# Performance work log

Measured on AMD Instinct MI355X. Metric: run time of the kernel, lower is better.

The kernel has to match this reference:

```python
"""Hybrid streaming-encoder trunk: DEPTH Hymba-style parallel-head-group layers.

Each layer (pre-RMSNorm before every sub-layer, plain residual adds):
  h += 0.5 * SwiGLU_1(rmsnorm(h))                      # macaron half-step FFN
  u  = rmsnorm(h); p = u @ w_in                         # ONE combined input projection
  y  = concat[ RWKV7_group(p[:, :, :RWKV_COLS]),        # RWKV-7 time mixing, 16 heads x 64
               FoX_group(p[:, :, RWKV_COLS:]) ]         # forgetting attention, 8 heads x 128
  h += y @ w_out                                        # ONE output projection
  h += 0.5 * SwiGLU_2(rmsnorm(h))                      # macaron half-step FFN
16 learned meta tokens are prepended before layer 0 and dropped after the final RMSNorm.
Both mixers are frame-causal (a frame reads only itself and earlier frames).

Inputs: x (BATCH, SEQ, D_MODEL) float32; per-layer parameters stacked on a leading
DEPTH axis; meta_tokens (N_META, D_MODEL); final_norm (D_MODEL,).
Output: (BATCH, SEQ, D_MODEL).
"""
import jax, jax.numpy as jnp
from jax import lax

D_MODEL = 2048
BATCH = 8
SEQ = 4096
DEPTH = 4

N_META = 16
D_MIX = D_MODEL
RWKV_WIDTH = D_MIX // 2
RWKV_HEAD = 64
RWKV_HEADS = RWKV_WIDTH // RWKV_HEAD
FOX_WIDTH = D_MIX - RWKV_WIDTH
FOX_HEAD = 128
FOX_HEADS = FOX_WIDTH // FOX_HEAD
W_LORA = 64
A_LORA = 64
G_LORA = 160
RWKV_COLS = 3 * RWKV_WIDTH + W_LORA + A_LORA + G_LORA
FOX_COLS = 3 * FOX_WIDTH + FOX_HEADS
D_IN = RWKV_COLS + FOX_COLS
D_FF = ((8 * D_MODEL // 3 + 255) // 256) * 256
Q_BLOCK = 128
NORM_EPS = 1e-6
LNX_EPS = 64e-5
L2_EPS = 1e-12
NEG_INF = -1e30


def rmsnorm(x, g):
    xf = x.astype(jnp.float32)
    y = xf * lax.rsqrt(jnp.mean(xf * xf, axis=-1, keepdims=True) + NORM_EPS)
    return (y * g.astype(jnp.float32)).astype(x.dtype)


def swiglu_ffn(x, w_gu, w_down):
    gate, up = jnp.split(x @ w_gu, 2, axis=-1)
    return (jax.nn.silu(gate) * up) @ w_down


def token_shift(p, mu):
    prev = jnp.pad(p, ((0, 0), (1, 0), (0, 0)))[:, :-1]
    return p + (prev - p) * mu


def rwkv7_scan(r, w, k, v, a, b):
    """All (B, L, H, N) float32. State S (B, H, N_value, N_key):
    S_t = S_{t-1} (diag(w_t) + a_t b_t^T) + v_t k_t^T ;  y_t = S_t r_t."""
    B, L, H, N = r.shape

    def step(S, inp):
        r_t, w_t, k_t, v_t, a_t, b_t = inp
        sa = jnp.einsum('bhvk,bhk->bhv', S, a_t)
        S = (S * w_t[:, :, None, :] + sa[..., None] * b_t[:, :, None, :]
             + v_t[..., None] * k_t[:, :, None, :])
        return S, jnp.einsum('bhvk,bhk->bhv', S, r_t)

    xs = tuple(jnp.swapaxes(t, 0, 1) for t in (r, w, k, v, a, b))
    S0 = jnp.zeros((B, H, N, N), jnp.float32)
    _, ys = lax.scan(step, S0, xs)
    return jnp.swapaxes(ys, 0, 1)


def rwkv7_group(p, mu, w0, w_up, a0, a_up, g_up, k_k, k_a, r_k, lnx_w, lnx_b):
    """RWKV-7 time mixing. p: (B, L, RWKV_COLS) -> (B, L, RWKV_WIDTH)."""
    B, L, _ = p.shape
    pf = token_shift(p.astype(jnp.float32), mu)
    c1 = RWKV_WIDTH
    c2, c3 = 2 * c1, 3 * c1
    c4 = c3 + W_LORA
    c5 = c4 + A_LORA
    r, k, v = pf[..., :c1], pf[..., c1:c2], pf[..., c2:c3]
    wd, ad, gd = pf[..., c3:c4], pf[..., c4:c5], pf[..., c5:]
    w_log = -jax.nn.softplus(-(w0 + jnp.tanh(wd) @ w_up)) - 0.5
    decay = jnp.exp(-jnp.exp(w_log))
    a = jax.nn.sigmoid(a0 + ad @ a_up)
    g = jax.nn.sigmoid(gd) @ g_up

    def heads(t):
        return t.reshape(B, L, RWKV_HEADS, RWKV_HEAD)

    kk = heads(k * k_k)
    kk = kk / jnp.maximum(jnp.sqrt(jnp.sum(kk * kk, axis=-1, keepdims=True)), L2_EPS)
    k = k * (1.0 + (a - 1.0) * k_a)
    rh, kh, vh, ah = heads(r), heads(k), heads(v), heads(a)
    y = rwkv7_scan(rh, heads(decay), kh, vh, -kk, kk * ah)
    mean = jnp.mean(y, axis=-1, keepdims=True)
    var = jnp.mean(jnp.square(y - mean), axis=-1, keepdims=True)
    y = ((y - mean) * lax.rsqrt(var + LNX_EPS)).reshape(B, L, RWKV_WIDTH) * lnx_w + lnx_b
    bonus = jnp.sum(rh * kh * r_k, axis=-1, keepdims=True) * vh
    out = (y + bonus.reshape(B, L, RWKV_WIDTH)) * g
    return out.astype(p.dtype)


def fox_group(p, b_f, out_gain):
    """Forgetting attention. p: (B, L, FOX_COLS) -> (B, L, FOX_WIDTH).
    logit[t, s] = q_t.k_s / sqrt(d) + sum_{s<j<=t} log f_j,  s <= t."""
    B, L, _ = p.shape
    W = FOX_WIDTH

    def heads(t):
        return jnp.transpose(t.reshape(B, L, FOX_HEADS, FOX_HEAD), (0, 2, 1, 3))

    q, k, v = heads(p[..., :W]), heads(p[..., W:2 * W]), heads(p[..., 2 * W:3 * W])
    log_f = jax.nn.log_sigmoid((p[..., 3 * W:] + b_f).astype(jnp.float32))
    c = jnp.transpose(jnp.cumsum(log_f, axis=1), (0, 2, 1))
    n_blocks = -(-L // Q_BLOCK)
    Lp = n_blocks * Q_BLOCK
    pad4 = ((0, 0), (0, 0), (0, Lp - L), (0, 0))
    q, k, v = [jnp.pad(t, pad4) for t in (q, k, v)]
    c = jnp.pad(c, ((0, 0), (0, 0), (0, Lp - L)))
    pos = jnp.arange(Lp)
    scale = FOX_HEAD ** -0.5
    outs = []
    for i in range(n_blocks):
        q0, q1 = i * Q_BLOCK, (i + 1) * Q_BLOCK
        s = jnp.einsum('bhqd,bhkd->bhqk', q[:, :, q0:q1], k[:, :, :q1]).astype(jnp.float32) * scale
        s = s + c[:, :, q0:q1, None] - c[:, :, None, :q1]
        mask = pos[None, :q1] <= pos[q0:q1, None]
        pr = jax.nn.softmax(jnp.where(mask, s, NEG_INF), axis=-1)
        outs.append(jnp.einsum('bhqk,bhkd->bhqd', pr.astype(v.dtype), v[:, :, :q1]))
    o = jnp.concatenate(outs, axis=2)[:, :, :L]
    o = jnp.transpose(o, (0, 2, 1, 3)).reshape(B, L, W)
    return rmsnorm(o, out_gain)


def setup_inputs(seed: int = 0) -> dict:
    key = jax.random.key(seed)
    ks = jax.random.split(key, 26)
    f32 = jnp.float32

    def nrm(k, shape, s):
        return jax.random.normal(k, shape, f32) * s

    def gain(k, shape):
        return 1.0 + 0.02 * jax.random.normal(k, shape, f32)

    return {
        "x": nrm(ks[0], (BATCH, SEQ, D_MODEL), 1.0),
        "meta_tokens": nrm(ks[1], (N_META, D_MODEL), 1.0),
        "ffn1_norm": gain(ks[2], (DEPTH, D_MODEL)),
        "ffn1_w_gu": nrm(ks[3], (DEPTH, D_MODEL, 2 * D_FF), D_MODEL ** -0.5),
        "ffn1_w_down": nrm(ks[4], (DEPTH, D_FF, D_MODEL), D_FF ** -0.5),
        "mix_norm": gain(ks[5], (DEPTH, D_MODEL)),
        "w_in": nrm(ks[6], (DEPTH, D_MODEL, D_IN), D_MODEL ** -0.5),
        "rwkv_mu": jax.random.uniform(ks[7], (DEPTH, RWKV_COLS), f32),
        "rwkv_w0": jax.random.uniform(ks[8], (DEPTH, RWKV_WIDTH), f32, -2.5, 0.5),
        "rwkv_w_up": nrm(ks[9], (DEPTH, W_LORA, RWKV_WIDTH), 0.5 * W_LORA ** -0.5),
        "rwkv_a0": nrm(ks[10], (DEPTH, RWKV_WIDTH), 0.1),
        "rwkv_a_up": nrm(ks[11], (DEPTH, A_LORA, RWKV_WIDTH), 0.5 * A_LORA ** -0.5),
        "rwkv_g_up": nrm(ks[12], (DEPTH, G_LORA, RWKV_WIDTH), G_LORA ** -0.5),
        "rwkv_k_k": 0.85 + nrm(ks[13], (DEPTH, RWKV_WIDTH), 0.05),
        "rwkv_k_a": 1.0 + nrm(ks[14], (DEPTH, RWKV_WIDTH), 0.05),
        "rwkv_r_k": nrm(ks[15], (DEPTH, RWKV_HEADS, RWKV_HEAD), 0.1),
        "rwkv_lnx_w": gain(ks[16], (DEPTH, RWKV_WIDTH)),
        "rwkv_lnx_b": nrm(ks[17], (DEPTH, RWKV_WIDTH), 0.02),
        "fox_b_f": jax.random.uniform(ks[18], (DEPTH, FOX_HEADS), f32, 1.0, 5.0),
        "fox_out_norm": gain(ks[19], (DEPTH, FOX_WIDTH)),
        "w_out": nrm(ks[20], (DEPTH, D_MIX, D_MODEL), D_MIX ** -0.5),
        "ffn2_norm": gain(ks[21], (DEPTH, D_MODEL)),
        "ffn2_w_gu": nrm(ks[22], (DEPTH, D_MODEL, 2 * D_FF), D_MODEL ** -0.5),
        "ffn2_w_down": nrm(ks[23], (DEPTH, D_FF, D_MODEL), D_FF ** -0.5),
        "final_norm": gain(ks[24], (D_MODEL,)),
    }


def reference(x, meta_tokens, ffn1_norm, ffn1_w_gu, ffn1_w_down, mix_norm, w_in,
              rwkv_mu, rwkv_w0, rwkv_w_up, rwkv_a0, rwkv_a_up, rwkv_g_up, rwkv_k_k,
              rwkv_k_a, rwkv_r_k, rwkv_lnx_w, rwkv_lnx_b, fox_b_f, fox_out_norm, w_out,
              ffn2_norm, ffn2_w_gu, ffn2_w_down, final_norm):
    B = x.shape[0]
    meta = jnp.broadcast_to(meta_tokens.astype(x.dtype)[None], (B, N_META, D_MODEL))
    h = jnp.concatenate([meta, x], axis=1)
    for l in range(DEPTH):
        h = h + 0.5 * swiglu_ffn(rmsnorm(h, ffn1_norm[l]), ffn1_w_gu[l], ffn1_w_down[l])
        p = rmsnorm(h, mix_norm[l]) @ w_in[l]
        y_rwkv = rwkv7_group(p[..., :RWKV_COLS], rwkv_mu[l], rwkv_w0[l], rwkv_w_up[l],
                             rwkv_a0[l], rwkv_a_up[l], rwkv_g_up[l], rwkv_k_k[l],
                             rwkv_k_a[l], rwkv_r_k[l], rwkv_lnx_w[l], rwkv_lnx_b[l])
        y_fox = fox_group(p[..., RWKV_COLS:], fox_b_f[l], fox_out_norm[l])
        h = h + jnp.concatenate([y_rwkv, y_fox], axis=-1) @ w_out[l]
        h = h + 0.5 * swiglu_ffn(rmsnorm(h, ffn2_norm[l]), ffn2_w_gu[l], ffn2_w_down[l])
    return rmsnorm(h, final_norm)[:, N_META:]
```

## Files before the change

### kernel.hip

```cpp
#include <hip/hip_runtime.h>
#include <hip/hip_bf16.h>
#include <cstdio>
#include <cstdint>

#define LAS __attribute__((address_space(3)))
namespace cfg {
constexpr int DM = 2048, NBATCH = 8, SEQ = 4096, NMETA = 16, DEPTH = 4;
constexpr int MMAIN = NBATCH * SEQ;
constexpr int MROWS = MMAIN + 256;
constexpr int DFF = 5632, NGU = 2 * DFF;
constexpr int RW = 1024, RH = 64, RNH = 16;
constexpr int FW = 1024, FH = 128, FNH = 8;
constexpr int RWKV_COLS = 3360, DIN = 6440;
constexpr int NIN = 6656;
constexpr int PRW = 3072, PSW = 512, QKVW = 3072;
constexpr int SEQP = 4160;
constexpr float NORM_EPS = 1e-6f, LNX_EPS = 64e-5f;
constexpr int NSS = 13;
constexpr size_t al256(size_t x) { return (x + 255) & ~(size_t)255; }
constexpr size_t WS_CTL = 0;
constexpr size_t CTL_BYTES = 65536;
constexpr size_t WS_SS = WS_CTL + CTL_BYTES;
constexpr size_t SS_BYTES = al256((size_t)NSS * 8 * MROWS * 4);
constexpr size_t ZERO_BYTES = CTL_BYTES + SS_BYTES;
constexpr size_t WS_SSM = WS_SS + SS_BYTES;
constexpr size_t SSM_BYTES = (size_t)NSS * 2048 * 4;
constexpr size_t WS_HMETA = WS_SSM + SSM_BYTES;
constexpr size_t WS_HB = WS_HMETA + (size_t)256 * DM * 4;
constexpr size_t WS_Y = WS_HB + (size_t)MROWS * DM * 2;
constexpr size_t WS_OVL = WS_Y + (size_t)MROWS * DM * 2;
constexpr size_t WS_ACT = WS_OVL;
constexpr size_t WS_PR = WS_OVL;
constexpr size_t WS_PS = WS_PR + (size_t)MROWS * PRW * 2;
constexpr size_t WS_QKV = WS_PS + (size_t)MROWS * PSW * 4;
constexpr size_t OVL_A = (size_t)MROWS * DFF * 2, OVL_B = (size_t)MROWS * PRW * 2 + (size_t)MROWS * PSW * 4 + (size_t)NBATCH * SEQP * QKVW * 2;
constexpr size_t WS_W = WS_OVL + al256(OVL_A > OVL_B ? OVL_A : OVL_B);
constexpr size_t W_GU = (size_t)NGU * DM * 2, W_D = (size_t)DM * DFF * 2, W_IN = (size_t)NIN * DM * 2, W_OUT = (size_t)DM * DM * 2;
constexpr size_t WO_GU1 = 0, WO_D1 = WO_GU1 + W_GU, WO_IN = WO_D1 + W_D, WO_OUT = WO_IN + W_IN, WO_GU2 = WO_OUT + W_OUT, WO_D2 = WO_GU2 + W_GU, W_LAYER = WO_D2 + W_D;
constexpr size_t WS_END = WS_W + (size_t)DEPTH * W_LAYER;
constexpr int LDS_BYTES = 147456;
constexpr int LDS_BARW = LDS_BYTES - 16;
}
__device__ __forceinline__ int ltid() { int t = (int)threadIdx.x; asm volatile("" : "+v"(t)); return t; }
__device__ __forceinline__ int lbid() { int t = (int)blockIdx.x; asm volatile("" : "+s"(t)); return t; }
__device__ __forceinline__ int lzero() { int t = 0; asm volatile("" : "+v"(t)); return t; }
namespace pg8 {
#define PG8_LAS __attribute__((address_space(3)))
typedef unsigned short bf16_t;
typedef short bf16x8 __attribute__((ext_vector_type(8)));
typedef float f32x4 __attribute__((ext_vector_type(4)));
typedef unsigned u32x4 __attribute__((ext_vector_type(4)));
constexpr int BM = 256, BK = 64, HALF = 128, HTB = HALF * BK * 2  , STAGE_BYTES = 8 * HTB, NXCD = 8, WGM = 8;

__host__ __device__ __forceinline__ int lds_byte(int r, int c) { const int st = (r >> 4) * 2 + (c >> 5), rr = r & 15, cc = c & 31, ob = rr * 64 + cc * 2; return st * 1024 + (ob ^ (((ob >> 9) & 1) << 5)); }
__host__ __device__ __forceinline__ void stage_rc(int b, int& R, int& C) { const int st = b / 1024, sb = b % 1024, swz = sb ^ (((sb >> 9) & 1) << 5); R = (st >> 1) * 16 + swz / 64; C = (st & 1) * 32 + (swz % 64) / 2; }
__host__ __device__ __forceinline__ int perm32(int rho) { const int n = rho >> 4, i = rho & 15; return 8 * (i >> 2) + 4 * n + (i & 3); }

struct Unit { int pm, pn; };
struct Gemm { const bf16_t* A; const bf16_t* Bt; int M, N, K; };

struct StaticOrder {
    int nM, nN, nwg, G, c;
    __host__ __device__ void init(int M, int N, int G_, int c_) { nM = M / BM; nN = N / BM; nwg = nM * nN; G = G_; c = c_; }
    __host__ __device__ bool next(int i, Unit& u) const {
        const long L = (long)i * G + c; if (L >= nwg) return false;
        int wgid = (int)L; { const int q = nwg / NXCD, r = nwg % NXCD, xcd = wgid % NXCD, off = wgid / NXCD; wgid = (xcd < r ? xcd * (q + 1) : r * (q + 1) + (xcd - r) * q) + off; }
        const int nig = WGM * nN, gid = wgid / nig, fm = gid * WGM, gsz = (nM - fm) < WGM ? (nM - fm) : WGM;
        u.pm = fm + ((wgid % nig) % gsz); u.pn = (wgid % nig) / gsz; return true;
    }
    __device__ __forceinline__ void a_ready(const Unit&) const {}
    __device__ __forceinline__ void done(const Unit&) const {}
};
// ... 283 lines not shown
__device__ __forceinline__ float wave_sum(float v) {
#pragma unroll
    for (int o = 32; o >= 1; o >>= 1) v += __shfl_xor(v, o);
    return v; }
__device__ __forceinline__ float wave_max(float v) {
#pragma unroll
    for (int o = 32; o >= 1; o >>= 1) v = fmaxf(v, __shfl_xor(v, o));
    return v; }
__device__ __forceinline__ float sigmoid_f(float x) { return __builtin_amdgcn_rcpf(1.0f + __expf(-x)); }

__device__ __forceinline__ void convert_tile(const float* __restrict__ src, bf16_t* __restrict__ dst, const float* __restrict__ gain, int K, int Nsrc, int kind, int tk, int tn, LAS float* T) {
    const int tid = ltid();
    {
        const int nl = (tid & 15) * 4, np = tn * 64 + nl; int sc;
        if (kind == 1) { const int pn = np >> 8, bj = (np >> 7) & 1, i = np & 127; sc = bj * cfg::DFF + pn * 128 + i; }
        else if (kind == 2) { sc = np < 3360 ? np : (np < 3368 ? 6432 + (np - 3360) : (np < 3584 ? -1 : 3360 + (np - 3584))); }
        else sc = np;
#pragma unroll
        for (int i = 0; i < 2; ++i) { const int kl = (tid >> 4) + 32 * i, k = tk * 64 + kl;
            f32x4 v = (f32x4){0.f, 0.f, 0.f, 0.f};
            if (sc >= 0) v = *(const f32x4*)(src + (size_t)k * Nsrc + sc);
            float g = 1.f; if (kind == 1 || kind == 2) g = gain[k]; else if (kind == 3) g = (k >= 1024) ? gain[k - 1024] : 1.f;
            T[kl * 65 + nl] = v[0] * g; T[kl * 65 + nl + 1] = v[1] * g; T[kl * 65 + nl + 2] = v[2] * g; T[kl * 65 + nl + 3] = v[3] * g; }
    }
    __syncthreads();
    {
        const int nl = tid >> 3, k8 = (tid & 7) * 8; u32x4 w;
        w.x = pk_bf16(T[(k8 + 0) * 65 + nl], T[(k8 + 1) * 65 + nl]); w.y = pk_bf16(T[(k8 + 2) * 65 + nl], T[(k8 + 3) * 65 + nl]);
        w.z = pk_bf16(T[(k8 + 4) * 65 + nl], T[(k8 + 5) * 65 + nl]); w.w = pk_bf16(T[(k8 + 6) * 65 + nl], T[(k8 + 7) * 65 + nl]);
        *(u32x4*)(dst + (size_t)(tn * 64 + nl) * K + tk * 64 + k8) = w;
    }
    __syncthreads();
}
__device__ __forceinline__ void phase_convert(PP P, LAS unsigned char* lds) {
    using namespace cfg;
    LAS float* T = (LAS float*)lds;
    constexpr int T_GU = (DM / 64) * (NGU / 64), T_D = (DFF / 64) * (DM / 64), T_IN = (DM / 64) * (NIN / 64), T_OUT = (DM / 64) * (DM / 64);
    constexpr int T_LAYER = 2 * T_GU + 2 * T_D + T_IN + T_OUT;
    for (int t = lbid(); t < DEPTH * T_LAYER; t += gridDim.x) {
        const int l = t / T_LAYER; int r = t - l * T_LAYER;
        bf16_t* wl = (bf16_t*)(P->ws + WS_W + (size_t)l * W_LAYER);
        const float* src; bf16_t* dst; const float* gain = nullptr; int K, Nsrc, kind, ntn;
        if (r < T_GU) { src = P->in[I_F1GU] + (size_t)l * DM * NGU; dst = (bf16_t*)((unsigned char*)wl + WO_GU1); gain = P->in[I_F1N] + l * DM; K = DM; Nsrc = NGU; kind = 1; ntn = NGU / 64; }
        else if ((r -= T_GU) < T_D) { src = P->in[I_F1D] + (size_t)l * DFF * DM; dst = (bf16_t*)((unsigned char*)wl + WO_D1); K = DFF; Nsrc = DM; kind = 0; ntn = DM / 64; }
        else if ((r -= T_D) < T_IN) { src = P->in[I_WIN] + (size_t)l * DM * DIN; dst = (bf16_t*)((unsigned char*)wl + WO_IN); gain = P->in[I_MIXN] + l * DM; K = DM; Nsrc = DIN; kind = 2; ntn = NIN / 64; }
        else if ((r -= T_IN) < T_OUT) { src = P->in[I_WOUT] + (size_t)l * DM * DM; dst = (bf16_t*)((unsigned char*)wl + WO_OUT); gain = P->in[I_FON] + l * FW; K = DM; Nsrc = DM; kind = 3; ntn = DM / 64; }
        else if ((r -= T_OUT) < T_GU) { src = P->in[I_F2GU] + (size_t)l * DM * NGU; dst = (bf16_t*)((unsigned char*)wl + WO_GU2); gain = P->in[I_F2N] + l * DM; K = DM; Nsrc = NGU; kind = 1; ntn = NGU / 64; }
        else { r -= T_GU; src = P->in[I_F2D] + (size_t)l * DFF * DM; dst = (bf16_t*)((unsigned char*)wl + WO_D2); K = DFF; Nsrc = DM; kind = 0; ntn = DM / 64; }
        convert_tile(src, dst, gain, K, Nsrc, kind, r / ntn, r % ntn, T);
    }
}
__device__ __forceinline__ void phase_init(PP P) {
    using namespace cfg;
    const int lane = ltid() & 63, gw = lbid() * 8 + (ltid() >> 6), nw = gridDim.x * 8;
    bf16_t* hb = (bf16_t*)(P->ws + WS_HB); float* ss0 = (float*)(P->ws + WS_SS);
    for (int row = gw; row < MROWS; row += nw) {
        const float* s = row < MMAIN ? P->in[I_X] + (size_t)row * DM : P->in[I_META] + (size_t)(row - MMAIN) * DM;
        float sq = 0.f;
#pragma unroll
        for (int i = 0; i < 4; ++i) { f32x4 v0 = (f32x4){0.f, 0.f, 0.f, 0.f}, v1 = v0; if (row < MMAIN + NMETA) { v0 = *(const f32x4*)(s + i * 512 + lane * 8); v1 = *(const f32x4*)(s + i * 512 + lane * 8 + 4); }
            sq += ((v0[0] * v0[0] + v0[1] * v0[1]) + (v0[2] * v0[2] + v0[3] * v0[3])) + ((v1[0] * v1[0] + v1[1] * v1[1]) + (v1[2] * v1[2] + v1[3] * v1[3]));
            u32x4 w; w.x = pk_bf16(v0[0], v0[1]); w.y = pk_bf16(v0[2], v0[3]); w.z = pk_bf16(v1[0], v1[1]); w.w = pk_bf16(v1[2], v1[3]); *(u32x4*)(hb + (size_t)row * DM + i * 512 + lane * 8) = w; }
        sq = wave_sum(sq);
        if (lane < 8) ss0[(size_t)lane * MROWS + row] = lane == 0 ? sq : 0.f;
        if (row >= MMAIN && row < MMAIN + NMETA) { float* ssm0 = (float*)(P->ws + WS_SSM); ssm0[lane * 16 + (row - MMAIN)] = lane == 0 ? sq : 0.f; ssm0[(64 + lane) * 16 + (row - MMAIN)] = 0.f; }
    }
}
__device__ __forceinline__ void phase_foxnorm(PP P) {
    using namespace cfg;
    const int lane = ltid() & 63, gw = lbid() * 8 + (ltid() >> 6), nw = gridDim.x * 8;
    bf16_t* y = (bf16_t*)(P->ws + WS_Y);
    for (int row = gw; row < MMAIN + NMETA; row += nw) {
        bf16_t* p = y + (size_t)row * DM + 1024 + lane * 16;
        u32x4 a = *(const u32x4*)p, b = *(const u32x4*)(p + 8); float v[16];
#pragma unroll
        for (int i = 0; i < 4; ++i) { v[2 * i] = __uint_as_float(a[i] << 16); v[2 * i + 1] = __uint_as_float(a[i] & 0xffff0000u); v[8 + 2 * i] = __uint_as_float(b[i] << 16); v[8 + 2 * i + 1] = __uint_as_float(b[i] & 0xffff0000u); }
        float sq = 0.f;
#pragma unroll
        for (int i = 0; i < 16; ++i) sq += v[i] * v[i];
        sq = wave_sum(sq); const float rs = __builtin_amdgcn_rsqf(sq * (1.0f / 1024.0f) + NORM_EPS);
#pragma unroll
        for (int i = 0; i < 4; ++i) { a[i] = pk_bf16(v[2 * i] * rs, v[2 * i + 1] * rs); b[i] = pk_bf16(v[8 + 2 * i] * rs, v[8 + 2 * i + 1] * rs); }
        *(u32x4*)p = a; *(u32x4*)(p + 8) = b;
    }
}
__device__ __forceinline__ void phase_final(PP P) {
    using namespace cfg;
    const int lane = ltid() & 63, gw = lbid() * 8 + (ltid() >> 6), nw = gridDim.x * 8;
    const float* g = P->in[I_FINN]; const bf16_t* hb = (const bf16_t*)(P->ws + WS_HB);
    for (int row = gw; row < MMAIN; row += nw) {
        float* d = P->out + (size_t)row * DM; f32x4 v[8]; float sq = 0.f;
#pragma unroll
        for (int i = 0; i < 4; ++i) { const u32x4 x = *(const u32x4*)(hb + (size_t)row * DM + i * 512 + lane * 8);
            v[2 * i] = (f32x4){__uint_as_float(x.x << 16), __uint_as_float(x.x & 0xffff0000u), __uint_as_float(x.y << 16), __uint_as_float(x.y & 0xffff0000u)};
            v[2 * i + 1] = (f32x4){__uint_as_float(x.z << 16), __uint_as_float(x.z & 0xffff0000u), __uint_as_float(x.w << 16), __uint_as_float(x.w & 0xffff0000u)}; }
#pragma unroll
        for (int i = 0; i < 8; ++i) sq += (v[i][0] * v[i][0] + v[i][1] * v[i][1]) + (v[i][2] * v[i][2] + v[i][3] * v[i][3]);
        sq = wave_sum(sq); const float rs = __builtin_amdgcn_rsqf(sq * (1.0f / 2048.0f) + NORM_EPS);
#pragma unroll
        for (int i = 0; i < 4; ++i) { const f32x4 g0 = *(const f32x4*)(g + i * 512 + lane * 8), g1 = *(const f32x4*)(g + i * 512 + lane * 8 + 4);
            *(f32x4*)(d + i * 512 + lane * 8) = v[2 * i] * rs * g0; *(f32x4*)(d + i * 512 + lane * 8 + 4) = v[2 * i + 1] * rs * g1; }
    }
}

__device__ __forceinline__ void rwkv_simple(PP P, int l, int b, int h, LAS unsigned char* lds) {
    using namespace cfg;
    const int tid = ltid(), lane = tid & 63, wave = tid >> 6;
    LAS bf16_t* WUP = (LAS bf16_t*)lds; LAS bf16_t* AUP = WUP + 4096; LAS bf16_t* GUP = AUP + 4096;
    LAS float* RAW = (LAS float*)(lds + 36864); LAS float* LX = RAW + 17 * 480; LAS float* Rm = LX + 16 * 288;
    LAS float* Wm = Rm + 1024; LAS float* KPm = Wm + 1024; LAS float* Vm = KPm + 1024; LAS float* Am = Vm + 1024; LAS float* Bm = Am + 1024; LAS float* Gm = Bm + 1024;
    LAS float* BON = Gm + 1024; LAS float* YR = BON + 16;
    const bf16_t* PR = (const bf16_t*)(P->ws + WS_PR); const float* PS = (const float*)(P->ws + WS_PS); bf16_t* Y = (bf16_t*)(P->ws + WS_Y);
    const float* mu = P->in[I_MU] + l * RWKV_COLS;
    for (int e = tid; e < 64 * 64; e += 512) { const int i = e >> 6, j = e & 63;
        WUP[e] = (bf16_t)(pk_bf16(P->in[I_WUP][((size_t)l * 64 + i) * RW + h * 64 + j], 0.f) & 0xffffu);
        AUP[e] = (bf16_t)(pk_bf16(P->in[I_AUP][((size_t)l * 64 + i) * RW + h * 64 + j], 0.f) & 0xffffu); }
    for (int e = tid; e < 160 * 64; e += 512) { const int i = e >> 6, j = e & 63; GUP[e] = (bf16_t)(pk_bf16(P->in[I_GUP][((size_t)l * 160 + i) * RW + h * 64 + j], 0.f) & 0xffffu); }
    for (int e = tid; e < 480; e += 512) RAW[e] = 0.f;
    const int hj = h * 64 + lane;
    const float w0 = P->in[I_W0][l * RW + hj], a0 = P->in[I_A0][l * RW + hj], kkw = P->in[I_KK][l * RW + hj], kaw = P->in[I_KA][l * RW + hj], rkw = P->in[I_RK][l * RW + hj];
    const float lnw = P->in[I_LNW][l * RW + hj], lnb = P->in[I_LNB][l * RW + hj];
    const float mur = mu[hj], muk = mu[1024 + hj], muv = mu[2048 + hj];
    float S[16];
#pragma unroll
    for (int j = 0; j < 16; ++j) S[j] = 0.f;
    __syncthreads();
    for (int c = 0; c < 257; ++c) {
        const int row0 = (c == 0) ? MMAIN : b * SEQ + (c - 1) * 16;
        for (int e = tid; e < 16 * 480; e += 512) { const int t = e / 480, cc = e - t * 480; const int row = row0 + t; float v;
            if (cc < 192) v = bf2f(PR[(size_t)row * PRW + (cc >> 6) * 1024 + h * 64 + (cc & 63)]); else v = PS[(size_t)row * PSW + (cc - 192)];
            RAW[(t + 1) * 480 + cc] = v; }
        __syncthreads();
        for (int e = tid; e < 16 * 288; e += 512) { const int t = e / 288, i = e - t * 288; const float cur = RAW[(t + 1) * 480 + 192 + i], prv = RAW[t * 480 + 192 + i];
            const float x = cur + (prv - cur) * mu[3072 + i];
// ... 561 lines not shown
__device__ __forceinline__ void fox_wg(PP P, int l, int a, char* lds) {
    using namespace cfg;
    typedef __hip_bfloat16 bf;
    const int bh = a >> 1, b = bh >> 3, h = bh & 7;
    float* bias = (float*)(lds + fox::BIAS_OFF); float* scr = (float*)(lds + fox::SCAN_OFF);
    fox_bias(P, l, b, h, bias, scr);
    const bf* QKV = (const bf*)(P->ws + WS_QKV); bf* Y = (bf*)(P->ws + WS_Y);
    const bf* Kb = QKV + (size_t)b * SEQP * QKVW + 1024 + h * 128; const bf* Vb = Kb + 1024; const bf* Qb = QKV + ((size_t)b * SEQP + 64) * QKVW + h * 128;
    bf* Ob = Y + (size_t)b * SEQ * DM + 1024 + h * 128;
    constexpr int W = 1 << 30;
    fox::Seam<bf> S;
    fox::BlockRef<bf, bf> cur = fox_mk(a, 0, Qb, Kb, Vb, Ob);
    fox::causal_swa_prime<bf, bf>(cur, W, lds, S);
#pragma unroll 1
    for (int idx = 0; idx < 8; ++idx) {
        const fox::BlockRef<bf, bf> nxt = (idx < 7) ? fox_mk(a, idx + 1, Qb, Kb, Vb, Ob) : cur;
        fox::causal_swa_block<bf, bf>(cur, nxt, SEQP, W, lds, S, bias);
        cur = nxt;
    }
    if (b == 0) fox_meta(P, h, bias);
}

#define WS_PTR(T, off) ((T*)(Q->ws + (off)))
#define SEAM() do { PP Qb_ = launder(P); XcdBarrier b_; b_.bar = (unsigned*)(Qb_->ws + WS_CTL); b_.x = xb_xcc_id(); b_.st = (volatile LAS unsigned*)(lds + LDS_BARW); xcd_barrier(b_); } while (0)
__global__ void __launch_bounds__(512, 2) hymba_fwd(Params Pv) {
    using namespace cfg;
    PP P = (PP)__builtin_amdgcn_kernarg_segment_ptr();
    extern __shared__ __attribute__((aligned(16))) unsigned char lds_raw[];
    LAS unsigned char* lds = (LAS unsigned char*)lds_raw;
    if (threadIdx.x < 4) ((LAS unsigned*)(lds + LDS_BARW))[threadIdx.x] = 0u;
    __syncthreads();
    { PP Q = launder(P); (void)xcd_barrier_post((unsigned*)(Q->ws + WS_CTL), (volatile LAS unsigned*)(lds + LDS_BARW)); }

    { PP Q = launder(P); phase_convert(Q, lds); phase_init(Q); }
    SEAM();
    {
        PP Q = launder(P); const unsigned char* wl = Q->ws + WS_W + (size_t)0 * W_LAYER;
        pg8::Gemm g{WS_PTR(const bf16_t, WS_HB), (const bf16_t*)(wl + WO_GU1), MMAIN, NGU, DM}; pg8::StaticOrder S; S.init(MMAIN, NGU, (int)gridDim.x, lbid());
        pg8::EpiGU E{WS_PTR(bf16_t, WS_ACT), WS_PTR(const float, WS_SS) + (size_t)(0) * 8 * MROWS};
        pg8::gemm_phase<pg8::EpiGU, pg8::StaticOrder, true, true>(lds, g, S, E);
        skinny_gu(WS_PTR(const bf16_t, WS_HB), g.Bt, WS_PTR(const float, WS_SSM) + (0) * 2048, WS_PTR(bf16_t, WS_ACT), lds);
    }
    SEAM();
    {
        PP Q = launder(P); const unsigned char* wl = Q->ws + WS_W + (size_t)0 * W_LAYER;
        pg8::Gemm g{WS_PTR(const bf16_t, WS_ACT), (const bf16_t*)(wl + WO_D1), MMAIN, DM, DFF}; pg8::StaticOrder S; S.init(MMAIN, DM, (int)gridDim.x, lbid());
        pg8::EpiRes E{WS_PTR(bf16_t, WS_HB), WS_PTR(float, WS_SS) + (size_t)(1) * 8 * MROWS, 0.5f, (LAS float*)(lds + 131072)};
        pg8::gemm_phase<pg8::EpiRes, pg8::StaticOrder, true, true>(lds, g, S, E);
        skinny_res(WS_PTR(const bf16_t, WS_ACT) + (size_t)MMAIN * DFF, DFF, g.Bt, WS_PTR(bf16_t, WS_HB), WS_PTR(float, WS_SSM) + (1) * 2048, 0.5f, lds);
    }
    SEAM();
    {
        PP Q = launder(P); const unsigned char* wl = Q->ws + WS_W + (size_t)0 * W_LAYER;
        pg8::Gemm g{WS_PTR(const bf16_t, WS_HB), (const bf16_t*)(wl + WO_IN), MMAIN, NIN, DM}; pg8::StaticOrder S; S.init(MMAIN, NIN, (int)gridDim.x, lbid());
        pg8::EpiP E{WS_PTR(bf16_t, WS_PR), WS_PTR(float, WS_PS), WS_PTR(bf16_t, WS_QKV), WS_PTR(const float, WS_SS) + (size_t)(1) * 8 * MROWS};
        pg8::gemm_phase<pg8::EpiP, pg8::StaticOrder, true, true>(lds, g, S, E);
        skinny_p(WS_PTR(const bf16_t, WS_HB), g.Bt, WS_PTR(const float, WS_SSM) + (1) * 2048, WS_PTR(bf16_t, WS_PR), WS_PTR(float, WS_PS), WS_PTR(bf16_t, WS_QKV), lds);
    }
    SEAM();
    {
        PP Q = launder(P); const int u = lbid();
        if (u < 128) rwkv_chunked(Q, 0, u >> 4, u & 15, lds);
        else fox_wg(Q, 0, u - 128, (char*)lds_raw);
    }
    SEAM();
    { PP Q = launder(P); phase_foxnorm(Q); }
    SEAM();
    {
        PP Q = launder(P); const unsigned char* wl = Q->ws + WS_W + (size_t)0 * W_LAYER;
        pg8::Gemm g{WS_PTR(const bf16_t, WS_Y), (const bf16_t*)(wl + WO_OUT), MMAIN, DM, DM}; pg8::StaticOrder S; S.init(MMAIN, DM, (int)gridDim.x, lbid());
        pg8::EpiRes E{WS_PTR(bf16_t, WS_HB), WS_PTR(float, WS_SS) + (size_t)(2) * 8 * MROWS, 1.0f, (LAS float*)(lds + 131072)};
        pg8::gemm_phase<pg8::EpiRes, pg8::StaticOrder, true, true>(lds, g, S, E);
        skinny_res(WS_PTR(const bf16_t, WS_Y) + (size_t)MMAIN * DM, DM, g.Bt, WS_PTR(bf16_t, WS_HB), WS_PTR(float, WS_SSM) + (2) * 2048, 1.0f, lds);
    }
    SEAM();
    {
        PP Q = launder(P); const unsigned char* wl = Q->ws + WS_W + (size_t)0 * W_LAYER;
        pg8::Gemm g{WS_PTR(const bf16_t, WS_HB), (const bf16_t*)(wl + WO_GU2), MMAIN, NGU, DM}; pg8::StaticOrder S; S.init(MMAIN, NGU, (int)gridDim.x, lbid());
        pg8::EpiGU E{WS_PTR(bf16_t, WS_ACT), WS_PTR(const float, WS_SS) + (size_t)(2) * 8 * MROWS};
        pg8::gemm_phase<pg8::EpiGU, pg8::StaticOrder, true, true>(lds, g, S, E);
        skinny_gu(WS_PTR(const bf16_t, WS_HB), g.Bt, WS_PTR(const float, WS_SSM) + (2) * 2048, WS_PTR(bf16_t, WS_ACT), lds);
    }
    SEAM();
    {
        PP Q = launder(P); const unsigned char* wl = Q->ws + WS_W + (size_t)0 * W_LAYER;
        pg8::Gemm g{WS_PTR(const bf16_t, WS_ACT), (const bf16_t*)(wl + WO_D2), MMAIN, DM, DFF}; pg8::StaticOrder S; S.init(MMAIN, DM, (int)gridDim.x, lbid());
        pg8::EpiRes E{WS_PTR(bf16_t, WS_HB), WS_PTR(float, WS_SS) + (size_t)(3) * 8 * MROWS, 0.5f, (LAS float*)(lds + 131072)};
        pg8::gemm_phase<pg8::EpiRes, pg8::StaticOrder, true, true>(lds, g, S, E);
        skinny_res(WS_PTR(const bf16_t, WS_ACT) + (size_t)MMAIN * DFF, DFF, g.Bt, WS_PTR(bf16_t, WS_HB), WS_PTR(float, WS_SSM) + (3) * 2048, 0.5f, lds);
    }
    SEAM();
    {
        PP Q = launder(P); const unsigned char* wl = Q->ws + WS_W + (size_t)1 * W_LAYER;
        pg8::Gemm g{WS_PTR(const bf16_t, WS_HB), (const bf16_t*)(wl + WO_GU1), MMAIN, NGU, DM}; pg8::StaticOrder S; S.init(MMAIN, NGU, (int)gridDim.x, lbid());
        pg8::EpiGU E{WS_PTR(bf16_t, WS_ACT), WS_PTR(const float, WS_SS) + (size_t)(3) * 8 * MROWS};
        pg8::gemm_phase<pg8::EpiGU, pg8::StaticOrder, true, true>(lds, g, S, E);
        skinny_gu(WS_PTR(const bf16_t, WS_HB), g.Bt, WS_PTR(const float, WS_SSM) + (3) * 2048, WS_PTR(bf16_t, WS_ACT), lds);
    }
    SEAM();
    {
        PP Q = launder(P); const unsigned char* wl = Q->ws + WS_W + (size_t)1 * W_LAYER;
        pg8::Gemm g{WS_PTR(const bf16_t, WS_ACT), (const bf16_t*)(wl + WO_D1), MMAIN, DM, DFF}; pg8::StaticOrder S; S.init(MMAIN, DM, (int)gridDim.x, lbid());
        pg8::EpiRes E{WS_PTR(bf16_t, WS_HB), WS_PTR(float, WS_SS) + (size_t)(4) * 8 * MROWS, 0.5f, (LAS float*)(lds + 131072)};
        pg8::gemm_phase<pg8::EpiRes, pg8::StaticOrder, true, true>(lds, g, S, E);
        skinny_res(WS_PTR(const bf16_t, WS_ACT) + (size_t)MMAIN * DFF, DFF, g.Bt, WS_PTR(bf16_t, WS_HB), WS_PTR(float, WS_SSM) + (4) * 2048, 0.5f, lds);
    }
    SEAM();
    {
        PP Q = launder(P); const unsigned char* wl = Q->ws + WS_W + (size_t)1 * W_LAYER;
        pg8::Gemm g{WS_PTR(const bf16_t, WS_HB), (const bf16_t*)(wl + WO_IN), MMAIN, NIN, DM}; pg8::StaticOrder S; S.init(MMAIN, NIN, (int)gridDim.x, lbid());
        pg8::EpiP E{WS_PTR(bf16_t, WS_PR), WS_PTR(float, WS_PS), WS_PTR(bf16_t, WS_QKV), WS_PTR(const float, WS_SS) + (size_t)(4) * 8 * MROWS};
        pg8::gemm_phase<pg8::EpiP, pg8::StaticOrder, true, true>(lds, g, S, E);
        skinny_p(WS_PTR(const bf16_t, WS_HB), g.Bt, WS_PTR(const float, WS_SSM) + (4) * 2048, WS_PTR(bf16_t, WS_PR), WS_PTR(float, WS_PS), WS_PTR(bf16_t, WS_QKV), lds);
    }
    SEAM();
    {
        PP Q = launder(P); const int u = lbid();
        if (u < 128) rwkv_chunked(Q, 1, u >> 4, u & 15, lds);
        else fox_wg(Q, 1, u - 128, (char*)lds_raw);
    }
    SEAM();
    { PP Q = launder(P); phase_foxnorm(Q); }
    SEAM();
    {
        PP Q = launder(P); const unsigned char* wl = Q->ws + WS_W + (size_t)1 * W_LAYER;
        pg8::Gemm g{WS_PTR(const bf16_t, WS_Y), (const bf16_t*)(wl + WO_OUT), MMAIN, DM, DM}; pg8::StaticOrder S; S.init(MMAIN, DM, (int)gridDim.x, lbid());
        pg8::EpiRes E{WS_PTR(bf16_t, WS_HB), WS_PTR(float, WS_SS) + (size_t)(5) * 8 * MROWS, 1.0f, (LAS float*)(lds + 131072)};
        pg8::gemm_phase<pg8::EpiRes, pg8::StaticOrder, true, true>(lds, g, S, E);
        skinny_res(WS_PTR(const bf16_t, WS_Y) + (size_t)MMAIN * DM, DM, g.Bt, WS_PTR(bf16_t, WS_HB), WS_PTR(float, WS_SSM) + (5) * 2048, 1.0f, lds);
    }
    SEAM();
    {
        PP Q = launder(P); const unsigned char* wl = Q->ws + WS_W + (size_t)1 * W_LAYER;
        pg8::Gemm g{WS_PTR(const bf16_t, WS_HB), (const bf16_t*)(wl + WO_GU2), MMAIN, NGU, DM}; pg8::StaticOrder S; S.init(MMAIN, NGU, (int)gridDim.x, lbid());
        pg8::EpiGU E{WS_PTR(bf16_t, WS_ACT), WS_PTR(const float, WS_SS) + (size_t)(5) * 8 * MROWS};
        pg8::gemm_phase<pg8::EpiGU, pg8::StaticOrder, true, true>(lds, g, S, E);
        skinny_gu(WS_PTR(const bf16_t, WS_HB), g.Bt, WS_PTR(const float, WS_SSM) + (5) * 2048, WS_PTR(bf16_t, WS_ACT), lds);
    }
    SEAM();
    {
        PP Q = launder(P); const unsigned char* wl = Q->ws + WS_W + (size_t)1 * W_LAYER;
        pg8::Gemm g{WS_PTR(const bf16_t, WS_ACT), (const bf16_t*)(wl + WO_D2), MMAIN, DM, DFF}; pg8::StaticOrder S; S.init(MMAIN, DM, (int)gridDim.x, lbid());
        pg8::EpiRes E{WS_PTR(bf16_t, WS_HB), WS_PTR(float, WS_SS) + (size_t)(6) * 8 * MROWS, 0.5f, (LAS float*)(lds + 131072)};
        pg8::gemm_phase<pg8::EpiRes, pg8::StaticOrder, true, true>(lds, g, S, E);
        skinny_res(WS_PTR(const bf16_t, WS_ACT) + (size_t)MMAIN * DFF, DFF, g.Bt, WS_PTR(bf16_t, WS_HB), WS_PTR(float, WS_SSM) + (6) * 2048, 0.5f, lds);
    }
    SEAM();
    {
        PP Q = launder(P); const unsigned char* wl = Q->ws + WS_W + (size_t)2 * W_LAYER;
        pg8::Gemm g{WS_PTR(const bf16_t, WS_HB), (const bf16_t*)(wl + WO_GU1), MMAIN, NGU, DM}; pg8::StaticOrder S; S.init(MMAIN, NGU, (int)gridDim.x, lbid());
        pg8::EpiGU E{WS_PTR(bf16_t, WS_ACT), WS_PTR(const float, WS_SS) + (size_t)(6) * 8 * MROWS};
        pg8::gemm_phase<pg8::EpiGU, pg8::StaticOrder, true, true>(lds, g, S, E);
        skinny_gu(WS_PTR(const bf16_t, WS_HB), g.Bt, WS_PTR(const float, WS_SSM) + (6) * 2048, WS_PTR(bf16_t, WS_ACT), lds);
    }
    SEAM();
    {
        PP Q = launder(P); const unsigned char* wl = Q->ws + WS_W + (size_t)2 * W_LAYER;
        pg8::Gemm g{WS_PTR(const bf16_t, WS_ACT), (const bf16_t*)(wl + WO_D1), MMAIN, DM, DFF}; pg8::StaticOrder S; S.init(MMAIN, DM, (int)gridDim.x, lbid());
        pg8::EpiRes E{WS_PTR(bf16_t, WS_HB), WS_PTR(float, WS_SS) + (size_t)(7) * 8 * MROWS, 0.5f, (LAS float*)(lds + 131072)};
        pg8::gemm_phase<pg8::EpiRes, pg8::StaticOrder, true, true>(lds, g, S, E);
        skinny_res(WS_PTR(const bf16_t, WS_ACT) + (size_t)MMAIN * DFF, DFF, g.Bt, WS_PTR(bf16_t, WS_HB), WS_PTR(float, WS_SSM) + (7) * 2048, 0.5f, lds);
    }
    SEAM();
    {
        PP Q = launder(P); const unsigned char* wl = Q->ws + WS_W + (size_t)2 * W_LAYER;
        pg8::Gemm g{WS_PTR(const bf16_t, WS_HB), (const bf16_t*)(wl + WO_IN), MMAIN, NIN, DM}; pg8::StaticOrder S; S.init(MMAIN, NIN, (int)gridDim.x, lbid());
        pg8::EpiP E{WS_PTR(bf16_t, WS_PR), WS_PTR(float, WS_PS), WS_PTR(bf16_t, WS_QKV), WS_PTR(const float, WS_SS) + (size_t)(7) * 8 * MROWS};
        pg8::gemm_phase<pg8::EpiP, pg8::StaticOrder, true, true>(lds, g, S, E);
        skinny_p(WS_PTR(const bf16_t, WS_HB), g.Bt, WS_PTR(const float, WS_SSM) + (7) * 2048, WS_PTR(bf16_t, WS_PR), WS_PTR(float, WS_PS), WS_PTR(bf16_t, WS_QKV), lds);
    }
    SEAM();
    {
        PP Q = launder(P); const int u = lbid();
        if (u < 128) rwkv_chunked(Q, 2, u >> 4, u & 15, lds);
        else fox_wg(Q, 2, u - 128, (char*)lds_raw);
    }
    SEAM();
    { PP Q = launder(P); phase_foxnorm(Q); }
    SEAM();
    {
        PP Q = launder(P); const unsigned char* wl = Q->ws + WS_W + (size_t)2 * W_LAYER;
        pg8::Gemm g{WS_PTR(const bf16_t, WS_Y), (const bf16_t*)(wl + WO_OUT), MMAIN, DM, DM}; pg8::StaticOrder S; S.init(MMAIN, DM, (int)gridDim.x, lbid());
        pg8::EpiRes E{WS_PTR(bf16_t, WS_HB), WS_PTR(float, WS_SS) + (size_t)(8) * 8 * MROWS, 1.0f, (LAS float*)(lds + 131072)};
        pg8::gemm_phase<pg8::EpiRes, pg8::StaticOrder, true, true>(lds, g, S, E);
        skinny_res(WS_PTR(const bf16_t, WS_Y) + (size_t)MMAIN * DM, DM, g.Bt, WS_PTR(bf16_t, WS_HB), WS_PTR(float, WS_SSM) + (8) * 2048, 1.0f, lds);
    }
    SEAM();
    {
        PP Q = launder(P); const unsigned char* wl = Q->ws + WS_W + (size_t)2 * W_LAYER;
        pg8::Gemm g{WS_PTR(const bf16_t, WS_HB), (const bf16_t*)(wl + WO_GU2), MMAIN, NGU, DM}; pg8::StaticOrder S; S.init(MMAIN, NGU, (int)gridDim.x, lbid());
        pg8::EpiGU E{WS_PTR(bf16_t, WS_ACT), WS_PTR(const float, WS_SS) + (size_t)(8) * 8 * MROWS};
        pg8::gemm_phase<pg8::EpiGU, pg8::StaticOrder, true, true>(lds, g, S, E);
        skinny_gu(WS_PTR(const bf16_t, WS_HB), g.Bt, WS_PTR(const float, WS_SSM) + (8) * 2048, WS_PTR(bf16_t, WS_ACT), lds);
    }
    SEAM();
    {
        PP Q = launder(P); const unsigned char* wl = Q->ws + WS_W + (size_t)2 * W_LAYER;
        pg8::Gemm g{WS_PTR(const bf16_t, WS_ACT), (const bf16_t*)(wl + WO_D2), MMAIN, DM, DFF}; pg8::StaticOrder S; S.init(MMAIN, DM, (int)gridDim.x, lbid());
        pg8::EpiRes E{WS_PTR(bf16_t, WS_HB), WS_PTR(float, WS_SS) + (size_t)(9) * 8 * MROWS, 0.5f, (LAS float*)(lds + 131072)};
        pg8::gemm_phase<pg8::EpiRes, pg8::StaticOrder, true, true>(lds, g, S, E);
        skinny_res(WS_PTR(const bf16_t, WS_ACT) + (size_t)MMAIN * DFF, DFF, g.Bt, WS_PTR(bf16_t, WS_HB), WS_PTR(float, WS_SSM) + (9) * 2048, 0.5f, lds);
    }
    SEAM();
    {
        PP Q = launder(P); const unsigned char* wl = Q->ws + WS_W + (size_t)3 * W_LAYER;
        pg8::Gemm g{WS_PTR(const bf16_t, WS_HB), (const bf16_t*)(wl + WO_GU1), MMAIN, NGU, DM}; pg8::StaticOrder S; S.init(MMAIN, NGU, (int)gridDim.x, lbid());
        pg8::EpiGU E{WS_PTR(bf16_t, WS_ACT), WS_PTR(const float, WS_SS) + (size_t)(9) * 8 * MROWS};
        pg8::gemm_phase<pg8::EpiGU, pg8::StaticOrder, true, true>(lds, g, S, E);
        skinny_gu(WS_PTR(const bf16_t, WS_HB), g.Bt, WS_PTR(const float, WS_SSM) + (9) * 2048, WS_PTR(bf16_t, WS_ACT), lds);
    }
    SEAM();
    {
        PP Q = launder(P); const unsigned char* wl = Q->ws + WS_W + (size_t)3 * W_LAYER;
        pg8::Gemm g{WS_PTR(const bf16_t, WS_ACT), (const bf16_t*)(wl + WO_D1), MMAIN, DM, DFF}; pg8::StaticOrder S; S.init(MMAIN, DM, (int)gridDim.x, lbid());
        pg8::EpiRes E{WS_PTR(bf16_t, WS_HB), WS_PTR(float, WS_SS) + (size_t)(10) * 8 * MROWS, 0.5f, (LAS float*)(lds + 131072)};
        pg8::gemm_phase<pg8::EpiRes, pg8::StaticOrder, true, true>(lds, g, S, E);
        skinny_res(WS_PTR(const bf16_t, WS_ACT) + (size_t)MMAIN * DFF, DFF, g.Bt, WS_PTR(bf16_t, WS_HB), WS_PTR(float, WS_SSM) + (10) * 2048, 0.5f, lds);
    }
    SEAM();
    {
        PP Q = launder(P); const unsigned char* wl = Q->ws + WS_W + (size_t)3 * W_LAYER;
        pg8::Gemm g{WS_PTR(const bf16_t, WS_HB), (const bf16_t*)(wl + WO_IN), MMAIN, NIN, DM}; pg8::StaticOrder S; S.init(MMAIN, NIN, (int)gridDim.x, lbid());
        pg8::EpiP E{WS_PTR(bf16_t, WS_PR), WS_PTR(float, WS_PS), WS_PTR(bf16_t, WS_QKV), WS_PTR(const float, WS_SS) + (size_t)(10) * 8 * MROWS};
        pg8::gemm_phase<pg8::EpiP, pg8::StaticOrder, true, true>(lds, g, S, E);
        skinny_p(WS_PTR(const bf16_t, WS_HB), g.Bt, WS_PTR(const float, WS_SSM) + (10) * 2048, WS_PTR(bf16_t, WS_PR), WS_PTR(float, WS_PS), WS_PTR(bf16_t, WS_QKV), lds);
    }
    SEAM();
    {
        PP Q = launder(P); const int u = lbid();
        if (u < 128) rwkv_chunked(Q, 3, u >> 4, u & 15, lds);
        else fox_wg(Q, 3, u - 128, (char*)lds_raw);
    }
    SEAM();
    { PP Q = launder(P); phase_foxnorm(Q); }
    SEAM();
    {
        PP Q = launder(P); const unsigned char* wl = Q->ws + WS_W + (size_t)3 * W_LAYER;
        pg8::Gemm g{WS_PTR(const bf16_t, WS_Y), (const bf16_t*)(wl + WO_OUT), MMAIN, DM, DM}; pg8::StaticOrder S; S.init(MMAIN, DM, (int)gridDim.x, lbid());
        pg8::EpiRes E{WS_PTR(bf16_t, WS_HB), WS_PTR(float, WS_SS) + (size_t)(11) * 8 * MROWS, 1.0f, (LAS float*)(lds + 131072)};
        pg8::gemm_phase<pg8::EpiRes, pg8::StaticOrder, true, true>(lds, g, S, E);
        skinny_res(WS_PTR(const bf16_t, WS_Y) + (size_t)MMAIN * DM, DM, g.Bt, WS_PTR(bf16_t, WS_HB), WS_PTR(float, WS_SSM) + (11) * 2048, 1.0f, lds);
    }
    SEAM();
    {
        PP Q = launder(P); const unsigned char* wl = Q->ws + WS_W + (size_t)3 * W_LAYER;
        pg8::Gemm g{WS_PTR(const bf16_t, WS_HB), (const bf16_t*)(wl + WO_GU2), MMAIN, NGU, DM}; pg8::StaticOrder S; S.init(MMAIN, NGU, (int)gridDim.x, lbid());
        pg8::EpiGU E{WS_PTR(bf16_t, WS_ACT), WS_PTR(const float, WS_SS) + (size_t)(11) * 8 * MROWS};
        pg8::gemm_phase<pg8::EpiGU, pg8::StaticOrder, true, true>(lds, g, S, E);
        skinny_gu(WS_PTR(const bf16_t, WS_HB), g.Bt, WS_PTR(const float, WS_SSM) + (11) * 2048, WS_PTR(bf16_t, WS_ACT), lds);
    }
    SEAM();
    {
        PP Q = launder(P); const unsigned char* wl = Q->ws + WS_W + (size_t)3 * W_LAYER;
        pg8::Gemm g{WS_PTR(const bf16_t, WS_ACT), (const bf16_t*)(wl + WO_D2), MMAIN, DM, DFF}; pg8::StaticOrder S; S.init(MMAIN, DM, (int)gridDim.x, lbid());
        pg8::EpiRes E{WS_PTR(bf16_t, WS_HB), WS_PTR(float, WS_SS) + (size_t)(12) * 8 * MROWS, 0.5f, (LAS float*)(lds + 131072)};
        pg8::gemm_phase<pg8::EpiRes, pg8::StaticOrder, true, true>(lds, g, S, E);
        skinny_res(WS_PTR(const bf16_t, WS_ACT) + (size_t)MMAIN * DFF, DFF, g.Bt, WS_PTR(bf16_t, WS_HB), WS_PTR(float, WS_SSM) + (12) * 2048, 0.5f, lds);
    }
    SEAM();
    { PP Q = launder(P); phase_final(Q); }
}

extern "C" void kernel_launch(void* const* d_in, const int* in_sizes, int n_in, void* d_out, int out_size, void* d_ws, size_t ws_size, hipStream_t stream) {
    using namespace cfg;
// ... 19 lines not shown
```

Baseline: 23.44 ms.

## Defer per-layer weight conversion into idle FoX workgroups during mixer phase

Weight conversion to bf16 used to run for all layers up front. Now only layer 0 is converted at startup, and the conversion for layer l+1 runs inside the mixer phase of layer l on the workgroups that handle FoX attention. Those workgroups finish before the RWKV chunked scan, so the change tries to hide conversion time behind the RWKV-bound phase. It also adds an unused phase_lx helper and an extra workspace region for it. The risk is that the FoX workgroups become the critical path if conversion takes longer than the RWKV imbalance.

```diff
diff --git a/kernel.hip b/kernel.hip
--- a/kernel.hip
+++ b/kernel.hip
@@ -37,7 +37,8 @@
 constexpr size_t WS_W = WS_OVL + al256(OVL_A > OVL_B ? OVL_A : OVL_B);
 constexpr size_t W_GU = (size_t)NGU * DM * 2, W_D = (size_t)DM * DFF * 2, W_IN = (size_t)NIN * DM * 2, W_OUT = (size_t)DM * DM * 2;
 constexpr size_t WO_GU1 = 0, WO_D1 = WO_GU1 + W_GU, WO_IN = WO_D1 + W_D, WO_OUT = WO_IN + W_IN, WO_GU2 = WO_OUT + W_OUT, WO_D2 = WO_GU2 + W_GU, W_LAYER = WO_D2 + W_D;
-constexpr size_t WS_END = WS_W + (size_t)DEPTH * W_LAYER;
+constexpr size_t WS_LXG = WS_W + (size_t)DEPTH * W_LAYER;
+constexpr size_t WS_END = WS_LXG + (size_t)DEPTH * MROWS * 320 * 2;
 constexpr int LDS_BYTES = 147456;
 constexpr int LDS_BARW = LDS_BYTES - 16;
 }
@@ -387,12 +388,12 @@
     }
     __syncthreads();
 }
-__device__ __forceinline__ void phase_convert(PP P, LAS unsigned char* lds) {
+__device__ __forceinline__ void phase_convert(PP P, LAS unsigned char* lds, int l0, int l1, int first, int nwg) {
     using namespace cfg;
     LAS float* T = (LAS float*)lds;
     constexpr int T_GU = (DM / 64) * (NGU / 64), T_D = (DFF / 64) * (DM / 64), T_IN = (DM / 64) * (NIN / 64), T_OUT = (DM / 64) * (DM / 64);
     constexpr int T_LAYER = 2 * T_GU + 2 * T_D + T_IN + T_OUT;
-    for (int t = lbid(); t < DEPTH * T_LAYER; t += gridDim.x) {
+    for (int t = l0 * T_LAYER + first; t < l1 * T_LAYER; t += nwg) {
         const int l = t / T_LAYER; int r = t - l * T_LAYER;
         bf16_t* wl = (bf16_t*)(P->ws + WS_W + (size_t)l * W_LAYER);
         const float* src; bf16_t* dst; const float* gain = nullptr; int K, Nsrc, kind, ntn;
@@ -455,6 +456,27 @@
 #pragma unroll
         for (int i = 0; i < 4; ++i) { const f32x4 g0 = *(const f32x4*)(g + i * 512 + lane * 8), g1 = *(const f32x4*)(g + i * 512 + lane * 8 + 4);
             *(f32x4*)(d + i * 512 + lane * 8) = v[2 * i] * rs * g0; *(f32x4*)(d + i * 512 + lane * 8 + 4) = v[2 * i + 1] * rs * g1; }
+    }
+}
+
+__device__ __forceinline__ void phase_lx(PP P, int l) {
+    using namespace cfg;
+    const int lane = ltid() & 63, gw = lbid() * 8 + (ltid() >> 6), nw = gridDim.x * 8;
+    const float* PS = (const float*)(P->ws + WS_PS); bf16_t* LXG = (bf16_t*)(P->ws + WS_LXG) + (size_t)l * MROWS * 320; const float* mu = P->in[I_MU] + l * RWKV_COLS + 3072;
+    if (lane < 36) {
+        const f32x4 m0 = *(const f32x4*)(mu + lane * 8), m1 = *(const f32x4*)(mu + lane * 8 + 4);
+        for (int row = gw; row < MMAIN + NMETA; row += nw) {
+            int prev; if (row >= MMAIN) prev = (row == MMAIN) ? -1 : row - 1; else prev = ((row & (SEQ - 1)) == 0) ? MMAIN + NMETA - 1 : row - 1;
+            const f32x4 c0 = *(const f32x4*)(PS + (size_t)row * PSW + lane * 8), c1 = *(const f32x4*)(PS + (size_t)row * PSW + lane * 8 + 4);
+            f32x4 p0 = (f32x4){0.f, 0.f, 0.f, 0.f}, p1 = p0; if (prev >= 0) { p0 = *(const f32x4*)(PS + (size_t)prev * PSW + lane * 8); p1 = *(const f32x4*)(PS + (size_t)prev * PSW + lane * 8 + 4); }
+            float x[8];
+#pragma unroll
+            for (int j = 0; j < 4; ++j) { x[j] = c0[j] + (p0[j] - c0[j]) * m0[j]; x[4 + j] = c1[j] + (p1[j] - c1[j]) * m1[j]; }
+#pragma unroll
+            for (int j = 0; j < 8; ++j) x[j] = lane < 8 ? 1.0f - 2.0f * __builtin_amdgcn_rcpf(__expf(2.0f * x[j]) + 1.0f) : (lane < 16 ? x[j] : __builtin_amdgcn_rcpf(1.0f + __expf(-x[j])));
+            u32x4 w; w.x = pk_bf16(x[0], x[1]); w.y = pk_bf16(x[2], x[3]); w.z = pk_bf16(x[4], x[5]); w.w = pk_bf16(x[6], x[7]);
+            *(u32x4*)(LXG + (size_t)row * 320 + lane * 8) = w;
+        }
     }
 }
 
@@ -1082,7 +1104,7 @@
     __syncthreads();
     { PP Q = launder(P); (void)xcd_barrier_post((unsigned*)(Q->ws + WS_CTL), (volatile LAS unsigned*)(lds + LDS_BARW)); }
 
-    { PP Q = launder(P); phase_convert(Q, lds); phase_init(Q); }
+    { PP Q = launder(P); phase_convert(Q, lds, 0, 1, lbid(), (int)gridDim.x); phase_init(Q); }
     SEAM();
     {
         PP Q = launder(P); const unsigned char* wl = Q->ws + WS_W + (size_t)0 * W_LAYER;
@@ -1111,7 +1133,7 @@
     {
         PP Q = launder(P); const int u = lbid();
         if (u < 128) rwkv_chunked(Q, 0, u >> 4, u & 15, lds);
-        else fox_wg(Q, 0, u - 128, (char*)lds_raw);
+        else { fox_wg(Q, 0, u - 128, (char*)lds_raw); __syncthreads(); phase_convert(launder(P), lds, 1, 2, u - 128, 128); }
     }
     SEAM();
     { PP Q = launder(P); phase_foxnorm(Q); }
@@ -1167,7 +1189,7 @@
     {
         PP Q = launder(P); const int u = lbid();
         if (u < 128) rwkv_chunked(Q, 1, u >> 4, u & 15, lds);
-        else fox_wg(Q, 1, u - 128, (char*)lds_raw);
+        else { fox_wg(Q, 1, u - 128, (char*)lds_raw); __syncthreads(); phase_convert(launder(P), lds, 2, 3, u - 128, 128); }
     }
     SEAM();
     { PP Q = launder(P); phase_foxnorm(Q); }
@@ -1223,7 +1245,7 @@
     {
         PP Q = launder(P); const int u = lbid();
         if (u < 128) rwkv_chunked(Q, 2, u >> 4, u & 15, lds);
-        else fox_wg(Q, 2, u - 128, (char*)lds_raw);
+        else { fox_wg(Q, 2, u - 128, (char*)lds_raw); __syncthreads(); phase_convert(launder(P), lds, 3, 4, u - 128, 128); }
     }
     SEAM();
     { PP Q = launder(P); phase_foxnorm(Q); }
@@ -1279,7 +1301,7 @@
     {
         PP Q = launder(P); const int u = lbid();
         if (u < 128) rwkv_chunked(Q, 3, u >> 4, u & 15, lds);
-        else fox_wg(Q, 3, u - 128, (char*)lds_raw);
+        else { fox_wg(Q, 3, u - 128, (char*)lds_raw);  }
     }
     SEAM();
     { PP Q = launder(P); phase_foxnorm(Q); }
```

Result: no change. 23.02 ms (-1.8%).
